# Optimization experiments

Hardware: AMD Instinct MI355X
Metric: run time of the kernel (lower is better)

## Reference

```python
import jax, jax.numpy as jnp
from jax import lax
import numpy as np

D_MODEL = 1024
BATCH = 4
SEQ = 4096
DEPTH = 1

N_MEM = 256
EPS = 1e-6
NEG = -1e30
ML_HEADS = 4
ML_DH = 128
ML_WIDTH = ML_HEADS * ML_DH
ML_CHUNK = 64
ML_CONV = 4
NSA_HEADS = 8
NSA_KV = 2
NSA_DH = 64
NSA_WIDTH = NSA_HEADS * NSA_DH
NSA_KV_WIDTH = NSA_KV * NSA_DH
CMP_LEN = 32
CMP_STRIDE = 16
CMP_HIDDEN = 256
SEL_LEN = 64
SEL_TOP = 16
WINDOW = 512
Q_BLOCK = 128
FORCE_BONUS = 1e3
XA_HEADS = 4
XA_DH = 128
XA_WIDTH = XA_HEADS * XA_DH
N_BRANCH = 3
BRANCH_WIDTH = 512
D_FF = 4 * D_MODEL
IN_SPLITS = (ML_WIDTH, ML_WIDTH, ML_WIDTH, ML_WIDTH, ML_HEADS, ML_HEADS,
             NSA_WIDTH, NSA_KV_WIDTH, NSA_KV_WIDTH, NSA_KV_WIDTH, NSA_KV_WIDTH, NSA_KV_WIDTH, NSA_KV_WIDTH,
             3 * NSA_HEADS, XA_WIDTH, N_BRANCH * D_MODEL)
D_IN = 4 * ML_WIDTH + 2 * ML_HEADS + NSA_WIDTH + 6 * NSA_KV_WIDTH + 3 * NSA_HEADS + XA_WIDTH + N_BRANCH * D_MODEL
ML_F_OFF = 4 * ML_WIDTH + ML_HEADS


def rmsnorm(x, g):
    xf = x.astype(jnp.float32)
    y = xf * lax.rsqrt(jnp.mean(xf * xf, axis=-1, keepdims=True) + EPS)
    return (y * g.astype(jnp.float32)).astype(x.dtype)


def alibi_slopes(n):
    return jnp.asarray(2.0 ** (-8.0 * np.arange(1, n + 1) / n), dtype=jnp.float32)


def causal_dwconv(x, w):
    K = w.shape[0]
    T = x.shape[1]
    xp = jnp.pad(x, ((0, 0), (K - 1, 0), (0, 0)))
    y = xp[:, K - 1:K - 1 + T] * w[0]
    for j in range(1, K):
        y = y + xp[:, K - 1 - j:K - 1 - j + T] * w[j]
    return y


def mlstm_chunkwise(q, k, v, i_pre, f_pre):
    f32 = jnp.float32
    B, T, H, Dh = q.shape
    L = ML_CHUNK
    NC = T // L
    def chunks(a):
        return a.astype(f32).reshape(B, NC, L, H, Dh).transpose(0, 3, 1, 2, 4)
    qc, kc, vc = chunks(q), chunks(k) * (Dh ** -0.5), chunks(v)
    li = i_pre.astype(f32).reshape(B, NC, L, H).transpose(0, 3, 1, 2)
    lf = jax.nn.log_sigmoid(f_pre.astype(f32)).reshape(B, NC, L, H).transpose(0, 3, 1, 2)
    b = jnp.cumsum(lf, axis=-1)
    g = b[..., -1]
    causal = np.tril(np.ones((L, L), dtype=bool))
    logD = jnp.where(causal, b[..., :, None] - b[..., None, :] + li[..., None, :], -jnp.inf)
    w_end = g[..., None] - b + li
    m_loc = jnp.max(w_end, axis=-1)
    e = jnp.exp(w_end - m_loc[..., None])
    A = jnp.einsum('bhcs,bhcsk,bhcsv->bhckv', e, kc, vc)
    nA = jnp.einsum('bhcs,bhcsk->bhck', e, kc)

    def step(carry, xs):
        C, n, m = carry
        g_c, m_c, A_c, nA_c = xs
        m_new = jnp.maximum(g_c + m, m_c)
        a = jnp.exp(g_c + m - m_new)
        bb = jnp.exp(m_c - m_new)
        C_new = a[..., None, None] * C + bb[..., None, None] * A_c
        n_new = a[..., None] * n + bb[..., None] * nA_c
        return (C_new, n_new, m_new), (C, n, m)

    init = (jnp.zeros((B, H, Dh, Dh), f32), jnp.zeros((B, H, Dh), f32), jnp.zeros((B, H), f32))
    xs = (jnp.moveaxis(g, 2, 0), jnp.moveaxis(m_loc, 2, 0), jnp.moveaxis(A, 2, 0), jnp.moveaxis(nA, 2, 0))
    _, (C_prev, n_prev, m_prev) = lax.scan(step, init, xs)
    C_prev = jnp.moveaxis(C_prev, 0, 2)
    n_prev = jnp.moveaxis(n_prev, 0, 2)
    m_prev = jnp.moveaxis(m_prev, 0, 2)
    inter_log = b + m_prev[..., None]
    m_t = jnp.maximum(inter_log, jnp.max(logD, axis=-1))
    S = jnp.einsum('bhctd,bhcsd->bhcts', qc, kc) * jnp.exp(logD - m_t[..., None])
    sc = jnp.exp(inter_log - m_t)
    num = jnp.einsum('bhcts,bhcsv->bhctv', S, vc) + sc[..., None] * jnp.einsum('bhctk,bhckv->bhctv', qc, C_prev)
    den = jnp.sum(S, axis=-1) + sc * jnp.einsum('bhctk,bhck->bhct', qc, n_prev)
    h = num / jnp.maximum(jnp.abs(den), jnp.exp(-m_t))[..., None]
    return h.transpose(0, 2, 3, 1, 4).reshape(B, T, H, Dh)


def compress_blocks(kv, pe, w1, w2):
    B, T, G, dh = kv.shape
    nb = (T - CMP_LEN) // CMP_STRIDE + 1
    idx = np.arange(nb)[:, None] * CMP_STRIDE + np.arange(CMP_LEN)[None, :]
    blk = kv[:, idx] + pe[:, None, :]
    blk = blk.transpose(0, 1, 3, 2, 4).reshape(B, nb, G, CMP_LEN * dh)
    return jax.nn.gelu(blk @ w1) @ w2


def nsa_attention(q, kc, vc, ks, vs, kw, vw, gates):
    f32 = jnp.float32
    B, T, H, dh = q.shape
    G = kc.shape[2]
    R = H // G
    nbc = kc.shape[1]
    nbs = T // SEL_LEN
    topn = min(SEL_TOP, nbs)
    scale = dh ** -0.5
    slopes = alibi_slopes(H).reshape(G, R)
    cmp_end = jnp.asarray(np.arange(nbc) * CMP_STRIDE + CMP_LEN - 1, jnp.int32)
    cs = np.arange(nbc) * CMP_STRIDE
    js = np.arange(nbs) * SEL_LEN
    overlap = jnp.asarray(((cs[:, None] < js[None, :] + SEL_LEN) & (cs[:, None] + CMP_LEN > js[None, :])).astype(np.float32))
    qg = q.astype(f32).reshape(B, T, G, R, dh)
    gg = gates.astype(f32).reshape(B, T, G, R, 3)
    kc = kc.astype(f32)
    vc = vc.astype(f32)
    ks_blk = ks.astype(f32).reshape(B, nbs, SEL_LEN, G, dh).transpose(0, 3, 1, 2, 4)
    vs_blk = vs.astype(f32).reshape(B, nbs, SEL_LEN, G, dh).transpose(0, 3, 1, 2, 4)
    kw_pad = jnp.pad(kw.astype(f32), ((0, 0), (WINDOW, 0), (0, 0), (0, 0)))
    vw_pad = jnp.pad(vw.astype(f32), ((0, 0), (WINDOW, 0), (0, 0), (0, 0)))
    b_ix = jnp.arange(B)[:, None, None, None]
    g_ix = jnp.arange(G)[None, None, :, None]
    blk_ids = jnp.arange(nbs)

    def one_block(c):
        t0 = c * Q_BLOCK
        qb = lax.dynamic_slice_in_dim(qg, t0, Q_BLOCK, axis=1) * scale
        gb = lax.dynamic_slice_in_dim(gg, t0, Q_BLOCK, axis=1)
        tpos = t0 + jnp.arange(Q_BLOCK)
        dist_c = tpos[:, None] - cmp_end[None, :]
        s_c = jnp.einsum('bqgrd,bngd->bqgrn', qb, kc) - slopes[:, :, None] * dist_c[:, None, None, :]
        ok_c = (dist_c >= 0)[:, None, None, :]
        p_c = jax.nn.softmax(jnp.where(ok_c, s_c, NEG), axis=-1) * ok_c
        o_c = jnp.einsum('bqgrn,bngd->bqgrd', p_c, vc)
        imp = jnp.einsum('bqgrn,nj->bqgj', p_c, overlap)
        cur = tpos // SEL_LEN
        sel_ok = (blk_ids[None, :] <= cur[:, None])[:, None, :]
        forced = ((blk_ids[None, :] == 0) | (blk_ids[None, :] == cur[:, None]) | (blk_ids[None, :] == cur[:, None] - 1))[:, None, :]
        score = jnp.where(sel_ok, imp + jnp.where(forced, FORCE_BONUS, 0.0), NEG)
        _, idx = lax.top_k(score, topn)
        k_sel = ks_blk[b_ix, g_ix, idx].reshape(B, Q_BLOCK, G, topn * SEL_LEN, dh)
        v_sel = vs_blk[b_ix, g_ix, idx].reshape(B, Q_BLOCK, G, topn * SEL_LEN, dh)
        kpos = (idx[..., None] * SEL_LEN + jnp.arange(SEL_LEN)).reshape(B, Q_BLOCK, G, topn * SEL_LEN)
        dist_s = tpos[None, :, None, None] - kpos
        s_s = jnp.einsum('bqgrd,bqgkd->bqgrk', qb, k_sel) - slopes[None, None, :, :, None] * dist_s[:, :, :, None, :]
        ok_s = (dist_s >= 0)[:, :, :, None, :]
        p_s = jax.nn.softmax(jnp.where(ok_s, s_s, NEG), axis=-1)
        o_s = jnp.einsum('bqgrk,bqgkd->bqgrd', p_s, v_sel)
        k_win = lax.dynamic_slice_in_dim(kw_pad, t0, Q_BLOCK + WINDOW, axis=1)
        v_win = lax.dynamic_slice_in_dim(vw_pad, t0, Q_BLOCK + WINDOW, axis=1)
        wpos = t0 - WINDOW + jnp.arange(Q_BLOCK + WINDOW)
        dist_w = tpos[:, None] - wpos[None, :]
        ok_w = ((dist_w >= 0) & (dist_w < WINDOW) & (wpos[None, :] >= 0))[:, None, None, :]
        s_w = jnp.einsum('bqgrd,bkgd->bqgrk', qb, k_win) - slopes[:, :, None] * dist_w[:, None, None, :]
        p_w = jax.nn.softmax(jnp.where(ok_w, s_w, NEG), axis=-1)
        o_w = jnp.einsum('bqgrk,bkgd->bqgrd', p_w, v_win)
        return gb[..., 0:1] * o_c + gb[..., 1:2] * o_s + gb[..., 2:3] * o_w

    out = lax.map(one_block, jnp.arange(T // Q_BLOCK))
    return jnp.moveaxis(out, 0, 1).reshape(B, T, H * dh)


def memory_cross_attention(q, mem_n, w_mem_kv):
    f32 = jnp.float32
    B, T, _ = q.shape
    M = mem_n.shape[1]
    kv = mem_n @ w_mem_kv
    mk, mv = jnp.split(kv, 2, axis=-1)
    qh = q.astype(f32).reshape(B, T, XA_HEADS, XA_DH) * (XA_DH ** -0.5)
    mk = mk.astype(f32).reshape(B, M, XA_HEADS, XA_DH)
    mv = mv.astype(f32).reshape(B, M, XA_HEADS, XA_DH)
    p = jax.nn.softmax(jnp.einsum('bthd,bmhd->bhtm', qh, mk), axis=-1)
    return jnp.einsum('bhtm,bmhd->bthd', p, mv).reshape(B, T, XA_WIDTH)


def hybrid_layer(h, mem, g_mix, w_in, b_in, ml_conv, ml_norm_g, cmp_pe, cmp_w1, cmp_w2,
                 g_mem, w_mem_kv, w_branch, w_out, g_ffn, w_ff1, w_ff2):
    f32 = jnp.float32
    B, T, _ = h.shape
    dt = h.dtype
    u = rmsnorm(h, g_mix)
    proj = u @ w_in + b_in
    splits = [int(s) for s in np.cumsum(IN_SPLITS)[:-1]]
    (ml_q, ml_k, ml_v, ml_o, ml_i, ml_f, ns_q, ns_kc, ns_vc, ns_ks, ns_vs, ns_kw, ns_vw,
     ns_g, xa_q, mg) = jnp.split(proj, splits, axis=-1)
    qk = jax.nn.silu(causal_dwconv(jnp.concatenate([ml_q, ml_k], axis=-1), ml_conv))
    mq, mk = jnp.split(qk, 2, axis=-1)
    hml = mlstm_chunkwise(mq.reshape(B, T, ML_HEADS, ML_DH), mk.reshape(B, T, ML_HEADS, ML_DH),
                          ml_v.reshape(B, T, ML_HEADS, ML_DH), ml_i, ml_f)
    hml = (hml * lax.rsqrt(jnp.mean(hml * hml, axis=-1, keepdims=True) + EPS)).reshape(B, T, ML_WIDTH)
    y_ml = (jax.nn.sigmoid(ml_o.astype(f32)) * hml * ml_norm_g.astype(f32)).astype(dt)
    kc = compress_blocks(ns_kc.reshape(B, T, NSA_KV, NSA_DH), cmp_pe[0], cmp_w1[0], cmp_w2[0])
    vc = compress_blocks(ns_vc.reshape(B, T, NSA_KV, NSA_DH), cmp_pe[1], cmp_w1[1], cmp_w2[1])
    y_nsa = nsa_attention(ns_q.reshape(B, T, NSA_HEADS, NSA_DH), kc, vc,
                          ns_ks.reshape(B, T, NSA_KV, NSA_DH), ns_vs.reshape(B, T, NSA_KV, NSA_DH),
                          ns_kw.reshape(B, T, NSA_KV, NSA_DH), ns_vw.reshape(B, T, NSA_KV, NSA_DH),
                          jax.nn.sigmoid(ns_g)).astype(dt)
    y_xa = memory_cross_attention(xa_q, rmsnorm(mem, g_mem), w_mem_kv).astype(dt)
    ys = jnp.stack([y_ml, y_nsa, y_xa], axis=2)
    ups = jnp.einsum('btjc,jcd->btjd', ys, w_branch)
    gates = jax.nn.sigmoid(mg.reshape(B, T, N_BRANCH, D_MODEL))
    merged = jnp.sum(gates * ups, axis=2)
    h = h + merged @ w_out
    a = rmsnorm(h, g_ffn) @ w_ff1
    return h + jnp.square(jax.nn.relu(a)) @ w_ff2


def setup_inputs(seed: int = 0) -> dict:
    key = jax.random.key(seed)
# ... rest of the reference not shown
```

## Files before the change

### kernel.hip

```cpp
#include <hip/hip_runtime.h>
#include <hip/hip_cooperative_groups.h>
#include <cstdio>
namespace cg = cooperative_groups;
#include <stdint.h>

typedef unsigned short bf16_t;
__device__ __forceinline__ float bf2f(bf16_t v) { return __uint_as_float(((unsigned)v) << 16); }
__device__ __forceinline__ bf16_t f2bf(float f) { unsigned u = __float_as_uint(f); return (bf16_t)((u + 0x7fffu + ((u >> 16) & 1u)) >> 16); }

constexpr int NB = 4, T = 4096, M = NB * T, D = 1024, DIN = 6944, FF = 4096;
constexpr float EPS = 1e-6f;
constexpr int C_MLI = 2048, C_NSG = 3336, C_MG = 3872;
constexpr int P_MLQ = 0, P_MLK = 512, P_MLV = 1024, P_MLO = 1536, P_NSQ = 2048, P_KC = 2560, P_VC = 2688, P_KS = 2816, P_VS = 2944, P_KW = 3072, P_VW = 3200, P_XAQ = 3328, PW = 3840;
constexpr size_t MiB = 1u << 20;
constexpr size_t WS_U = 40 * MiB;
constexpr size_t WS_P = 72 * MiB;
constexpr size_t WS_Y = 192 * MiB;
constexpr size_t WS_AFFN = 200 * MiB;
constexpr size_t WS_S32 = 240 * MiB;
constexpr size_t WS_MEMN = 242 * MiB;
constexpr size_t WS_MEMKV = 244 * MiB;
constexpr size_t WS_KC = 246 * MiB;
constexpr size_t WS_VC = 246 * MiB + 512 * 1024;
constexpr size_t WS_NA = 247 * MiB;
constexpr size_t WS_G = 248 * MiB;
constexpr size_t WS_MLOC = 248 * MiB + 4096;
constexpr size_t WS_MPREV = 248 * MiB + 8192;

__device__ __forceinline__ float wave_sum(float v) {
#pragma unroll
    for (int o = 1; o < 64; o <<= 1) v += __shfl_xor(v, o);
    return v;
}
__device__ __forceinline__ float wave_max(float v) {
#pragma unroll
    for (int o = 1; o < 64; o <<= 1) v = fmaxf(v, __shfl_xor(v, o));
    return v;
}

__device__ __forceinline__ float logsig(float x) { return fminf(x, 0.f) - log1pf(__expf(-fabsf(x))); }
namespace pg8 {
#define PG8_LAS __attribute__((address_space(3)))
typedef unsigned short bf16_t;
typedef short bf16x8 __attribute__((ext_vector_type(8)));
typedef float f32x4 __attribute__((ext_vector_type(4)));
typedef unsigned u32x4 __attribute__((ext_vector_type(4)));
constexpr int BM = 256, BK = 64, HALF = 128, HTB = HALF * BK * 2  , STAGE_BYTES = 8 * HTB, NXCD = 8, WGM = 8;

__host__ __device__ __forceinline__ int lds_byte(int r, int c) { const int st = (r >> 4) * 2 + (c >> 5), rr = r & 15, cc = c & 31, ob = rr * 64 + cc * 2; return st * 1024 + (ob ^ (((ob >> 9) & 1) << 5)); }
__host__ __device__ __forceinline__ void stage_rc(int b, int& R, int& C) { const int st = b / 1024, sb = b % 1024, swz = sb ^ (((sb >> 9) & 1) << 5); R = (st >> 1) * 16 + swz / 64; C = (st & 1) * 32 + (swz % 64) / 2; }
__host__ __device__ __forceinline__ int perm32(int rho) { const int n = rho >> 4, i = rho & 15; return 8 * (i >> 2) + 4 * n + (i & 3); }

struct Unit { int pm, pn, j; };
struct Gemm { const bf16_t* A; const bf16_t* Bt; int M, N, K; };

struct StaticOrder {
    int nM, nN, nwg, G, c;
    __host__ __device__ void init(int M, int N, int G_, int c_) { nM = M / BM; nN = N / BM; nwg = nM * nN; G = G_; c = c_; }
    __host__ __device__ bool next(int i, Unit& u) const {
        const long L = (long)i * G + c; if (L >= nwg) return false;
        int wgid = (int)L; { const int q = nwg / NXCD, r = nwg % NXCD, xcd = wgid % NXCD, off = wgid / NXCD; wgid = (xcd < r ? xcd * (q + 1) : r * (q + 1) + (xcd - r) * q) + off; }
        const int nig = WGM * nN, gid = wgid / nig, fm = gid * WGM, gsz = (nM - fm) < WGM ? (nM - fm) : WGM;
        u.pm = fm + ((wgid % nig) % gsz); u.pn = (wgid % nig) / gsz; u.j = 0; return true;
    }
    __device__ __forceinline__ const char* pa(const Gemm& g, const Unit& u, size_t tstep) const { return (const char*)g.A + (size_t)u.pm * tstep; }
    __device__ __forceinline__ const char* pb(const Gemm& g, const Unit& u, size_t tstep) const { return (const char*)g.Bt + (size_t)u.pn * tstep; }
    __device__ __forceinline__ void a_ready(const Unit&) const {}
    __device__ __forceinline__ void done(const Unit&) const {}
};

struct MergeOrder {
    StaticOrder so; size_t sa, sb;
    __device__ __forceinline__ bool next(int i, Unit& u) const { if (i >= 3) return false; const bool ok = so.next(0, u); u.j = i; return ok; }
    __device__ __forceinline__ const char* pa(const Gemm& g, const Unit& u, size_t tstep) const { return (const char*)g.A + (size_t)u.j * sa + (size_t)u.pm * tstep; }
    __device__ __forceinline__ const char* pb(const Gemm& g, const Unit& u, size_t tstep) const { return (const char*)g.Bt + (size_t)u.j * sb + (size_t)u.pn * tstep; }
    __device__ __forceinline__ void a_ready(const Unit&) const {}
    __device__ __forceinline__ void done(const Unit&) const {}
};
typedef float f32x2_t __attribute__((ext_vector_type(2))); typedef __bf16 bf16x2_t __attribute__((ext_vector_type(2)));
__device__ __forceinline__ unsigned cvt_pk_bf16(float lo, float hi) { f32x2_t v = {lo, hi}; bf16x2_t b = __builtin_convertvector(v, bf16x2_t); return __builtin_bit_cast(unsigned, b); }
typedef float f32x2 __attribute__((ext_vector_type(2)));

typedef unsigned u32x2 __attribute__((ext_vector_type(2)));
__device__ __forceinline__ float bflo(unsigned w) { return __uint_as_float(w << 16); }
__device__ __forceinline__ float bfhi(unsigned w) { return __uint_as_float(w & 0xffff0000u); }
template <int ACT> __device__ __forceinline__ f32x4 act4(f32x4 v) {
    if (ACT == 1) { f32x4 o; for (int e = 0; e < 4; ++e) o[e] = __builtin_amdgcn_rcpf(1.f + __expf(-v[e])); return o; }
    if (ACT == 2) { f32x4 o; for (int e = 0; e < 4; ++e) { const float r = fmaxf(v[e], 0.f); o[e] = r * r; } return o; }
    return v;
}
template <int ACT> struct EpiStore {
    static constexpr bool PERM = true, AFTER_DRAIN = false;
    bf16_t* O; const float* bias; float* S32; int ldc, small_pn;
    __device__ __forceinline__ void operator()(const f32x4 (&acc)[2][2][4][2], const Unit& u, int wr, int wc, int fr, int fq) const {
        asm volatile("s_waitcnt vmcnt(0)" ::: "memory");
        const int row0 = u.pm * BM + wr * 64 + fr, col0 = u.pn * BM + wc * 32 + 8 * fq;
        if (u.pn == small_pn) {
            if (wc == 0) {
                const f32x4 b0 = *(const f32x4*)(bias + col0), b1 = *(const f32x4*)(bias + col0 + 4);
#pragma unroll
                for (int ai = 0; ai < 2; ++ai)
#pragma unroll
                    for (int m = 0; m < 4; ++m) { float* rp = S32 + (size_t)(row0 + ai * HALF + m * 16) * 32 + 8 * fq;
                        *(f32x4*)rp = acc[ai][0][m][0] + acc[ai][1][m][0] + b0; *(f32x4*)(rp + 4) = acc[ai][0][m][1] + acc[ai][1][m][1] + b1; }
            }
            return;
        }
        f32x4 bv[2][2];
#pragma unroll
        for (int bj = 0; bj < 2; ++bj)
#pragma unroll
            for (int n = 0; n < 2; ++n) bv[bj][n] = bias ? *(const f32x4*)(bias + col0 + bj * HALF + 4 * n) : (f32x4){0.f, 0.f, 0.f, 0.f};
#pragma unroll
        for (int ai = 0; ai < 2; ++ai)
#pragma unroll
            for (int m = 0; m < 4; ++m) { bf16_t* rowp = O + (size_t)(row0 + ai * HALF + m * 16) * ldc + col0;
#pragma unroll
                for (int bj = 0; bj < 2; ++bj) { const f32x4 v0 = act4<ACT>(acc[ai][bj][m][0] + bv[bj][0]), v1 = act4<ACT>(acc[ai][bj][m][1] + bv[bj][1]);
                    u32x4 w; w.x = cvt_pk_bf16(v0[0], v0[1]); w.y = cvt_pk_bf16(v0[2], v0[3]); w.z = cvt_pk_bf16(v1[0], v1[1]); w.w = cvt_pk_bf16(v1[2], v1[3]);
                    *(u32x4*)(rowp + bj * HALF) = w; } }
    }
};
struct EpiMergeG {
    static constexpr bool PERM = true, AFTER_DRAIN = false;
    const bf16_t* G; bf16_t* Mp; bf16_t* Mb;
    __device__ __forceinline__ void operator()(const f32x4 (&acc)[2][2][4][2], const Unit& u, int wr, int wc, int fr, int fq) const {
        const int j = u.j;
        asm volatile("s_waitcnt vmcnt(0)" ::: "memory");
        const int row0 = u.pm * BM + wr * 64 + fr, col0 = u.pn * BM + wc * 32 + 8 * fq;
        bf16_t* dst = (j < 2) ? Mp : Mb;
#pragma unroll
        for (int ai = 0; ai < 2; ++ai)
#pragma unroll
            for (int m = 0; m < 4; ++m) { const size_t row = (size_t)(row0 + ai * HALF + m * 16);
#pragma unroll
                for (int bj = 0; bj < 2; ++bj) { const int col = col0 + bj * HALF;
                    const u32x4 gw = *(const u32x4*)(G + row * 3072 + j * 1024 + col);
                    f32x4 v0 = (f32x4){bflo(gw.x), bfhi(gw.x), bflo(gw.y), bfhi(gw.y)} * acc[ai][bj][m][0], v1 = (f32x4){bflo(gw.z), bfhi(gw.z), bflo(gw.w), bfhi(gw.w)} * acc[ai][bj][m][1];
                    if (j > 0) { const u32x4 pw = *(const u32x4*)(Mp + row * 1024 + col); v0 += (f32x4){bflo(pw.x), bfhi(pw.x), bflo(pw.y), bfhi(pw.y)}; v1 += (f32x4){bflo(pw.z), bfhi(pw.z), bflo(pw.w), bfhi(pw.w)}; }
                    u32x4 w; w.x = cvt_pk_bf16(v0[0], v0[1]); w.y = cvt_pk_bf16(v0[2], v0[3]); w.z = cvt_pk_bf16(v1[0], v1[1]); w.w = cvt_pk_bf16(v1[2], v1[3]); *(u32x4*)(dst + row * 1024 + col) = w; } }
    }
};
struct EpiResidF {
    static constexpr bool PERM = true, AFTER_DRAIN = false;
    const float* X; float* O;
    __device__ __forceinline__ void operator()(const f32x4 (&acc)[2][2][4][2], const Unit& u, int wr, int wc, int fr, int fq) const {
        asm volatile("s_waitcnt vmcnt(0)" ::: "memory");
        const int row0 = u.pm * BM + wr * 64 + fr, col0 = u.pn * BM + wc * 32 + 8 * fq;
#pragma unroll
        for (int ai = 0; ai < 2; ++ai)
#pragma unroll
            for (int m = 0; m < 4; ++m) { const size_t off = (size_t)(row0 + ai * HALF + m * 16) * 1024 + col0;
#pragma unroll
                for (int bj = 0; bj < 2; ++bj) { const f32x4 x0 = *(const f32x4*)(X + off + bj * HALF), x1 = *(const f32x4*)(X + off + bj * HALF + 4);
                    *(f32x4*)(O + off + bj * HALF) = x0 + acc[ai][bj][m][0]; *(f32x4*)(O + off + bj * HALF + 4) = x1 + acc[ai][bj][m][1]; } }
    }
};
struct EpiResRms {
    static constexpr bool PERM = false, AFTER_DRAIN = true;
    const float* R; float* Hout; float* Nf; bf16_t* Nb; const float* gain; float* xbuf; unsigned* cnt;
    __device__ __forceinline__ void fused(f32x4 (&acc)[2][2][4][2], const Unit& u, int wr, int wc, int fr, int fq, PG8_LAS unsigned char* lds, int wid, int lane) const {
        PG8_LAS float* Pp = (PG8_LAS float*)lds; PG8_LAS float* S = (PG8_LAS float*)(lds + 4096);
        const int col0 = u.pn * BM + wc * 32 + 4 * fq;
#pragma unroll
        for (int ai = 0; ai < 2; ++ai)
#pragma unroll
            for (int m = 0; m < 4; ++m) { const size_t off = (size_t)(u.pm * BM + ai * HALF + wr * 64 + m * 16 + fr) * 1024 + col0; float sq = 0.f;
#pragma unroll
                for (int bj = 0; bj < 2; ++bj)
#pragma unroll
                    for (int n = 0; n < 2; ++n) { const f32x4 v = acc[ai][bj][m][n] + *(const f32x4*)(R + off + bj * HALF + n * 16); acc[ai][bj][m][n] = v; sq += (v[0] * v[0] + v[1] * v[1]) + (v[2] * v[2] + v[3] * v[3]); }
                sq += __shfl_xor(sq, 16); sq += __shfl_xor(sq, 32);
                if (fq == 0) Pp[(ai * HALF + wr * 64 + m * 16 + fr) * 4 + wc] = sq; }
        asm volatile("s_waitcnt lgkmcnt(0)" ::: "memory"); __builtin_amdgcn_s_barrier(); asm volatile("" ::: "memory");
        const int row = wid * 32 + (lane & 31);
        if (lane < 32) { const float tot = (Pp[row * 4 + 0] + Pp[row * 4 + 1]) + (Pp[row * 4 + 2] + Pp[row * 4 + 3]);
            __hip_atomic_store(xbuf + ((size_t)(u.pm * BM + row) * 4 + u.pn), tot, __ATOMIC_RELAXED, __HIP_MEMORY_SCOPE_AGENT); }
        asm volatile("s_waitcnt vmcnt(0)" ::: "memory");
        if (lane == 0) __hip_atomic_fetch_add(cnt + 64 * u.pm, 1u, __ATOMIC_RELAXED, __HIP_MEMORY_SCOPE_AGENT);
        if (wid == 0) { unsigned sp = 0;
            while ((unsigned)__builtin_amdgcn_readfirstlane(__hip_atomic_load(cnt + 64 * u.pm, __ATOMIC_RELAXED, __HIP_MEMORY_SCOPE_AGENT)) < 32u) { __builtin_amdgcn_s_sleep(2); if (++sp > (1u << 22)) break; }
            __builtin_amdgcn_fence(__ATOMIC_ACQUIRE, "agent"); }
        asm volatile("s_waitcnt vmcnt(0) lgkmcnt(0)" ::: "memory"); __builtin_amdgcn_s_barrier(); asm volatile("" ::: "memory");
        if (lane < 32) { const float* slot = xbuf + (size_t)(u.pm * BM + row) * 4; float t = 0.f;
#pragma unroll
            for (int q = 0; q < 4; ++q) t += __hip_atomic_load(slot + q, __ATOMIC_RELAXED, __HIP_MEMORY_SCOPE_AGENT);
            S[row] = rsqrtf(t * (1.0f / 1024.0f) + 1e-6f); }
        asm volatile("s_waitcnt lgkmcnt(0)" ::: "memory"); __builtin_amdgcn_s_barrier(); asm volatile("" ::: "memory");
        f32x4 gv[2][2];
#pragma unroll
        for (int bj = 0; bj < 2; ++bj)
#pragma unroll
            for (int n = 0; n < 2; ++n) gv[bj][n] = *(const f32x4*)(gain + col0 + bj * HALF + n * 16);
// ... 632 lines not shown
        for (int vb = 0; vb < 4; ++vb) { const int v = (vb0 + vb) * 16 + i; const float o = bf2f(ov[vb][r]);
            Yml[(m0 + t) * 512 + h * 128 + v] = f2bf(__builtin_amdgcn_rcpf(1.f + __expf(-o)) * hv[vb][r] * rinv * ng[vb]); } }
    __syncthreads();
}
}

namespace cmpr {
using nsa::bf16x8; using nsa::f32x4; using nsa::u32x4; using nsa::mfma16; using nsa::pkbf;
constexpr int RSX = 144, L_X = 0, L_PE = 272 * RSX  , L_H = L_PE + 8192, RSH = 528;
__device__ __forceinline__ void unit(NLAS char* lds, const bf16_t* P, const float* pe, const bf16_t* W1t, const bf16_t* W2t, bf16_t* KC, bf16_t* VC, int u) {
    const int tid = threadIdx.x, lane = tid & 63, w = __builtin_amdgcn_readfirstlane(tid >> 6), i = lane & 15, g = lane >> 4;
    const int nt = u & 15, gq = (u >> 4) & 1, b = (u >> 5) & 3, kv = u >> 7;
    const int pcol = (kv ? P_VC : P_KC) + gq * 64, tok0 = 256 * nt;
    for (int ch = tid; ch < 272 * 8; ch += 512) { const int row = ch >> 3, c8 = (ch & 7) * 8, tok = tok0 + row;
        u32x4 v = (u32x4){0u, 0u, 0u, 0u}; if (tok < T) v = *(const u32x4*)(P + ((size_t)b * T + tok) * PW + pcol + c8);
        *(NLAS u32x4*)(lds + L_X + row * RSX + c8 * 2) = v; }
    for (int e = tid; e < 2048; e += 512) ((NLAS float*)(lds + L_PE))[e] = pe[kv * 2048 + e];
    __syncthreads();
    f32x4 acc[2]; acc[0] = (f32x4){0.f, 0.f, 0.f, 0.f}; acc[1] = acc[0];
    const bf16_t* wb = W1t + ((size_t)kv * 256 + 32 * w + i) * 2048 + 8 * g;
#define CMPR_LOAD(dst, k0_) { _Pragma("unroll") for (int kk = 0; kk < 8; ++kk) { dst[kk][0] = *(const bf16x8*)(wb + 32 * ((k0_) + kk)); dst[kk][1] = *(const bf16x8*)(wb + 16 * 2048 + 32 * ((k0_) + kk)); } }
#define CMPR_COMP(src, k0_) { _Pragma("unroll") for (int kk = 0; kk < 8; ++kk) { const int ks = (k0_) + kk, l = ks >> 1, dh = ks & 1; \
            const u32x4 raw = *(const NLAS u32x4*)(lds + L_X + (16 * i + l) * RSX + dh * 64 + 16 * g); \
            const NLAS float* pp = (const NLAS float*)(lds + L_PE) + l * 64 + dh * 32 + 8 * g; const f32x4 p0 = *(const NLAS f32x4*)pp, p1 = *(const NLAS f32x4*)(pp + 4); \
            u32x4 a; a.x = pkbf(pg8::bflo(raw.x) + p0[0], pg8::bfhi(raw.x) + p0[1]); a.y = pkbf(pg8::bflo(raw.y) + p0[2], pg8::bfhi(raw.y) + p0[3]); \
            a.z = pkbf(pg8::bflo(raw.z) + p1[0], pg8::bfhi(raw.z) + p1[1]); a.w = pkbf(pg8::bflo(raw.w) + p1[2], pg8::bfhi(raw.w) + p1[3]); \
            const bf16x8 af = __builtin_bit_cast(bf16x8, a); \
            acc[0] = mfma16(af, src[kk][0], acc[0]); acc[1] = mfma16(af, src[kk][1], acc[1]); } }
    { bf16x8 bA[8][2], bB[8][2];
      CMPR_LOAD(bA, 0)
#pragma unroll 1
      for (int k0 = 0; k0 < 64; k0 += 16) { CMPR_LOAD(bB, k0 + 8) CMPR_COMP(bA, k0) if (k0 + 16 < 64) CMPR_LOAD(bA, k0 + 16) CMPR_COMP(bB, k0 + 8) } }
#undef CMPR_LOAD
#undef CMPR_COMP
#pragma unroll
    for (int cb = 0; cb < 2; ++cb)
#pragma unroll
        for (int r = 0; r < 4; ++r) { const float x = acc[cb][r], uu = 0.7978845608028654f * (x + 0.044715f * x * x * x); const float gl = x * __builtin_amdgcn_rcpf(1.f + __expf(-2.f * uu));
            *(NLAS bf16_t*)(lds + L_H + (4 * g + r) * RSH + (32 * w + cb * 16 + i) * 2) = f2bf(gl); }
    __syncthreads();
    if (w < 4) { f32x4 o = (f32x4){0.f, 0.f, 0.f, 0.f}; const bf16_t* w2 = W2t + ((size_t)kv * 64 + 16 * w + i) * 256 + 8 * g;
#pragma unroll
        for (int ks = 0; ks < 8; ++ks) o = mfma16(*(const NLAS bf16x8*)(lds + L_H + i * RSH + (32 * ks + 8 * g) * 2), *(const bf16x8*)(w2 + 32 * ks), o);
        bf16_t* dst = (kv ? VC : KC);
#pragma unroll
        for (int r = 0; r < 4; ++r) dst[((size_t)(b * 256 + 16 * nt + 4 * g + r) * 2 + gq) * 64 + 16 * w + i] = f2bf(o[r]); }
    __syncthreads();
}
}

#define LAS __attribute__((address_space(3)))
constexpr int NTHREADS = 512, LDS_BYTES = 147456;
constexpr size_t WS_WIN = 1 * MiB, WS_WG = 9 * MiB, WS_WBR = 15 * MiB, WS_WOUT = 18 * MiB, WS_WFF1 = 20 * MiB, WS_WFF2 = 28 * MiB, WS_WMKV = 36 * MiB, WS_WC1 = 38 * MiB;
constexpr size_t WS_BIASP = 249 * MiB, WS_XCH = 250 * MiB;
#define XB_TMO      128
#define XB_XCNT(j)  (256  + 64 * (j))
#define XB_XSUB(j)  (1280 + 64 * (j))
#define XB_XGEN(j)  (2304 + 64 * (j))
#define XB_TOP      3328
#define XB_TOPGEN   3392
#define XCD_BAR_WORDS 3456
#define XB_SPIN_CAP (1u << 18)

__device__ __forceinline__ unsigned xb_ld(unsigned* p)              { return __hip_atomic_load(p, __ATOMIC_RELAXED, __HIP_MEMORY_SCOPE_AGENT); }
__device__ __forceinline__ unsigned xb_add(unsigned* p, unsigned v) { return __hip_atomic_fetch_add(p, v, __ATOMIC_RELAXED, __HIP_MEMORY_SCOPE_AGENT); }
__device__ __forceinline__ unsigned xb_xcc_id() { return (unsigned)__builtin_amdgcn_s_getreg((3 << 11) | 20) & 0xFu; }
#define XB_SPIN(cond, bar) do { unsigned _sp = 0; while (cond) { __builtin_amdgcn_s_sleep(1); \
    if ((++_sp & 255u) == 0u) { if (xb_ld(&(bar)[XB_TMO])) break; if (_sp > XB_SPIN_CAP) { atomicAdd(&(bar)[XB_TMO], 1u); break; } } } } while (0)

struct XcdBarrier {
    unsigned* bar; unsigned x;
    volatile LAS unsigned* st;
};

__device__ __forceinline__ XcdBarrier xcd_barrier_post(unsigned* bar, volatile LAS unsigned* st) {
    XcdBarrier b; b.bar = bar; b.x = xb_xcc_id(); b.st = st;
    if (threadIdx.x == 0) (void)xb_add(&bar[XB_XCNT(b.x)], 1u);
    return b;
}
__device__ __forceinline__ void xcd_barrier_complete(unsigned* bar, unsigned x, unsigned& nloc, unsigned& nx) {
    const unsigned G = gridDim.x * gridDim.y * gridDim.z;
    unsigned sum, cnt, mine, sp = 0u;
    for (;;) {
        sum = 0u; cnt = 0u; mine = 0u;
#pragma unroll
        for (unsigned j = 0; j < 16; ++j) { const unsigned c = xb_ld(&bar[XB_XCNT(j)]); sum += c; cnt += (c > 0u) ? 1u : 0u; mine = (j == x) ? c : mine; }
        if (sum == G) break;
        __builtin_amdgcn_s_sleep(1);
        if ((++sp & 255u) == 0u) { if (xb_ld(&bar[XB_TMO])) break; if (sp > XB_SPIN_CAP) { atomicAdd(&bar[XB_TMO], 1u); break; } }
    }
    nloc = mine > 0u ? mine : 1u; nx = cnt > 0u ? cnt : 1u;
}

__device__ __forceinline__ void xcd_barrier(const XcdBarrier& b) {
    asm volatile("s_waitcnt vmcnt(0)" ::: "memory");
    __syncthreads();
    if (threadIdx.x == 0) {
        unsigned* bar = b.bar;
        __builtin_amdgcn_s_waitcnt(0);
        unsigned nloc = b.st[0], nx = b.st[1];
        if (nloc == 0u) { xcd_barrier_complete(bar, b.x, nloc, nx); b.st[0] = nloc; b.st[1] = nx; }
        const unsigned old = xb_add(&bar[XB_XSUB(b.x)], 1u);
        const unsigned gen = old / nloc;
        if (old + 1u == (gen + 1u) * nloc) {
            __builtin_amdgcn_fence(__ATOMIC_RELEASE, "agent");
            asm volatile("s_waitcnt vmcnt(0)" ::: "memory");
            const unsigned og = xb_add(&bar[XB_TOP], 1u);
            const unsigned tg = og / nx;
            if (og + 1u == (tg + 1u) * nx) xb_add(&bar[XB_TOPGEN], 1u);
            else XB_SPIN(xb_ld(&bar[XB_TOPGEN]) == tg, bar);
            __builtin_amdgcn_fence(__ATOMIC_ACQUIRE, "agent");
            xb_add(&bar[XB_XGEN(b.x)], 1u);
            asm volatile("s_waitcnt vmcnt(0)" ::: "memory");
        } else {
            XB_SPIN(xb_ld(&bar[XB_XGEN(b.x)]) == gen, bar);
            __builtin_amdgcn_fence(__ATOMIC_ACQUIRE, "agent");
            asm volatile("s_waitcnt vmcnt(0)" ::: "memory");
        }
    }
    __syncthreads();
}

struct Args { const float* in[18]; float* out; unsigned char* ws; int ph_lo, ph_hi; };
__device__ __forceinline__ unsigned pk2(float lo, float hi) { return (unsigned)f2bf(lo) | ((unsigned)f2bf(hi) << 16); }
typedef unsigned v4u __attribute__((ext_vector_type(4)));
typedef float f32x4 __attribute__((ext_vector_type(4)));
__device__ __forceinline__ void tr_item(const float* W, int ld, int ncols, int K, bf16_t* WT, int row_off, LAS float* scr, int item, int lane) {
    const int nblk = ncols / 32, kb = item / nblk, nb = item % nblk, k0 = 64 * kb, n0 = 32 * nb;
#pragma unroll 8
    for (int i = 0; i < 32; ++i) { const int kk = 2 * i + (lane >> 5); scr[kk * 33 + (lane & 31)] = W[(size_t)(k0 + kk) * ld + n0 + (lane & 31)]; }
    asm volatile("s_waitcnt lgkmcnt(0)" ::: "memory");
    const int c = lane & 7;
#pragma unroll
    for (int j = 0; j < 4; ++j) { const int n = (lane >> 3) + 8 * j; const LAS float* s = scr + (8 * c) * 33 + n;
        v4u o; o.x = pk2(s[0 * 33], s[1 * 33]); o.y = pk2(s[2 * 33], s[3 * 33]); o.z = pk2(s[4 * 33], s[5 * 33]); o.w = pk2(s[6 * 33], s[7 * 33]);
        *(v4u*)(WT + (size_t)(row_off + n0 + n) * K + k0 + 8 * c) = o; }
    asm volatile("s_waitcnt lgkmcnt(0)" ::: "memory");
}
__device__ __forceinline__ void rms_row_wave(const float* xrow, const float* g, bf16_t* orow, int lane) {
    const f32x4* xr = (const f32x4*)xrow + lane; const f32x4* gr = (const f32x4*)g + lane;
    f32x4 v[4]; float s = 0.f;
#pragma unroll
    for (int j = 0; j < 4; ++j) { v[j] = xr[64 * j]; s += (v[j].x * v[j].x + v[j].y * v[j].y) + (v[j].z * v[j].z + v[j].w * v[j].w); }
    const float r = rsqrtf(wave_sum(s) * (1.f / D) + EPS);
    unsigned long long* o8 = (unsigned long long*)orow + lane;
#pragma unroll
    for (int j = 0; j < 4; ++j) { const f32x4 gg = gr[64 * j]; o8[64 * j] = (unsigned long long)pk2(v[j].x * r * gg.x, v[j].y * r * gg.y) | ((unsigned long long)pk2(v[j].z * r * gg.z, v[j].w * r * gg.w) << 32); }
}
__device__ __forceinline__ int small_src_col(int c) { return c < 8 ? C_MLI + c : C_NSG + (c - 8); }
__global__ void __launch_bounds__(NTHREADS, 2) mega(Args a) {
    extern __shared__ __attribute__((aligned(16))) unsigned char lds_raw[];
    char* lds = (char*)lds_raw;
    LAS unsigned char* lds3 = (LAS unsigned char*)lds_raw;
    const float* x = a.in[0]; const float* mem = a.in[1]; const float* g_mix = a.in[2]; const float* w_in = a.in[3];
    const float* b_in = a.in[4]; const float* ml_conv = a.in[5]; const float* ml_norm_g = a.in[6]; const float* cmp_pe = a.in[7];
    const float* cmp_w1 = a.in[8]; const float* cmp_w2 = a.in[9]; const float* g_mem = a.in[10]; const float* w_mem_kv = a.in[11];
    const float* w_branch = a.in[12]; const float* w_out = a.in[13]; const float* g_ffn = a.in[14]; const float* w_ff1 = a.in[15];
    const float* w_ff2 = a.in[16]; const float* g_final = a.in[17];
    char* ws = (char*)a.ws; float* out = a.out;
    bf16_t* U = (bf16_t*)(ws + WS_U); bf16_t* P = (bf16_t*)(ws + WS_P);
    bf16_t* Yml = (bf16_t*)(ws + WS_Y); bf16_t* Ynsa = Yml + (size_t)M * 512; bf16_t* Yxa = Ynsa + (size_t)M * 512;
    float* S32 = (float*)(ws + WS_S32); bf16_t* MEMN = (bf16_t*)(ws + WS_MEMN); bf16_t* MEMKV = (bf16_t*)(ws + WS_MEMKV);
    bf16_t* KC = (bf16_t*)(ws + WS_KC); bf16_t* VC = (bf16_t*)(ws + WS_VC);
    float* NA = (float*)(ws + WS_NA); float* Gc = (float*)(ws + WS_G); float* Mloc = (float*)(ws + WS_MLOC); float* Mprev = (float*)(ws + WS_MPREV);
    bf16_t* Abuf = (bf16_t*)out;
    bf16_t* GATES = P; bf16_t* MERGED = U; bf16_t* AFFN = (bf16_t*)(ws + WS_AFFN); bf16_t* HBUF = P;
    bf16_t* Wi = (bf16_t*)(ws + WS_WIN); bf16_t* Wg = (bf16_t*)(ws + WS_WG); bf16_t* Wbr = (bf16_t*)(ws + WS_WBR); bf16_t* Wo = (bf16_t*)(ws + WS_WOUT);
    bf16_t* Wf1 = (bf16_t*)(ws + WS_WFF1); bf16_t* Wf2 = (bf16_t*)(ws + WS_WFF2); bf16_t* Wmkv = (bf16_t*)(ws + WS_WMKV);
    float* biasP = (float*)(ws + WS_BIASP); bf16_t* Wc1 = (bf16_t*)(ws + WS_WC1); bf16_t* Wc2 = (bf16_t*)(ws + WS_BIASP + 65536);
    const int tid = threadIdx.x, lane = tid & 63, wave = __builtin_amdgcn_readfirstlane(tid >> 6);
    const int G = gridDim.x, bid = blockIdx.x;
    const int lo = a.ph_lo, hi = a.ph_hi;
    volatile LAS unsigned* xbst = (volatile LAS unsigned*)(lds3 + LDS_BYTES - 64);
    if (tid < 2) xbst[tid] = 0u;
    __syncthreads();
    const XcdBarrier bar = xcd_barrier_post((unsigned*)ws, xbst);
#define PHASE(k) if (lo <= (k) && (k) < hi)
#define SEAM(k) if (lo <= (k) && (k) + 1 < hi) xcd_barrier(bar)
    PHASE(0) {
        LAS float* scr = (LAS float*)(lds3 + wave * 16384);
        const int gw = bid * 8 + wave, NGW = G * 8;
        constexpr int I0 = 16 * 64, I1 = 16 * 40, I2 = 16 * 16, I3 = 16 * 96, I4 = 8 * 32, I5 = 16 * 32, I6 = 16 * 128, I7 = 64 * 32, I8 = 16 * 32;
        constexpr int I9 = 32 * 8, I10 = 4 * 2;
        constexpr int NITEMS = I0 + I1 + I2 + I3 + 3 * I4 + I5 + I6 + I7 + I8 + 2 * I9 + 2 * I10;
        for (int it = gw; it < NITEMS; it += NGW) {
            int r = it;
            if (r < I0) { tr_item(w_in, DIN, 2048, 1024, Wi, 0, scr, r, lane); continue; } r -= I0;
            if (r < I1) { tr_item(w_in + 2056, DIN, 1280, 1024, Wi, 2048, scr, r, lane); continue; } r -= I1;
            if (r < I2) { tr_item(w_in + 3360, DIN, 512, 1024, Wi, 3328, scr, r, lane); continue; } r -= I2;
            if (r < I3) { tr_item(w_in + C_MG, DIN, 3072, 1024, Wg, 0, scr, r, lane); continue; } r -= I3;
            if (r < 3 * I4) { const int j = r / I4; tr_item(w_branch + (size_t)j * 512 * 1024, 1024, 1024, 512, Wbr + (size_t)j * 1024 * 512, 0, scr, r % I4, lane); continue; } r -= 3 * I4;
            if (r < I5) { tr_item(w_out, 1024, 1024, 1024, Wo, 0, scr, r, lane); continue; } r -= I5;
            if (r < I6) { tr_item(w_ff1, FF, FF, 1024, Wf1, 0, scr, r, lane); continue; } r -= I6;
            if (r < I7) { tr_item(w_ff2, 1024, 1024, FF, Wf2, 0, scr, r, lane); continue; } r -= I7;
            if (r < I8) { tr_item(w_mem_kv, 1024, 1024, 1024, Wmkv, 0, scr, r, lane); continue; } r -= I8;
            if (r < 2 * I9) { const int kv = r / I9; tr_item(cmp_w1 + (size_t)kv * 2048 * 256, 256, 256, 2048, Wc1 + (size_t)kv * 256 * 2048, 0, scr, r % I9, lane); continue; } r -= 2 * I9;
            { const int kv = r / I10; tr_item(cmp_w2 + (size_t)kv * 256 * 64, 64, 64, 256, Wc2 + (size_t)kv * 64 * 256, 0, scr, r % I10, lane); }
        }
        for (int i = bid * NTHREADS + tid; i < 256 * 1024; i += G * NTHREADS) { const int r = i >> 10, k = i & 1023; bf16_t v = 0;
            if (r < 32) v = f2bf(w_in[(size_t)k * DIN + small_src_col(r)]);
            else if (r >= 128 && r < 160) { const float w = w_in[(size_t)k * DIN + small_src_col(r - 128)]; v = f2bf(w - bf2f(f2bf(w))); }
            Wi[(size_t)(3840 + r) * 1024 + k] = v; }
        for (int c = bid * NTHREADS + tid; c < 4096; c += G * NTHREADS) { float v = 0.f;
            if (c < 2048) v = b_in[c]; else if (c < 3328) v = b_in[c + 8]; else if (c < 3840) v = b_in[c + 32]; else if (c < 3872) v = b_in[small_src_col(c - 3840)];
            biasP[c] = v; }
        for (int m = gw; m < M; m += NGW) rms_row_wave(x + (size_t)m * D, g_mix, U + (size_t)m * D, lane);
        for (int m = gw; m < 1024; m += NGW) rms_row_wave(mem + (size_t)m * D, g_mem, MEMN + (size_t)m * D, lane);
    }
    SEAM(0);
    PHASE(1) {
        { pg8::Gemm g{U, Wi, M, 4096, D}; pg8::StaticOrder S; S.init(M, 4096, G, bid);
          pg8::EpiStore<0> E{P, biasP, S32, PW, 15};
          pg8::gemm_phase<pg8::EpiStore<0>, pg8::StaticOrder, true, true>(lds3, g, S, E); }
    }
    SEAM(1);
    PHASE(2) { for (int tl_ = bid; tl_ < 256; tl_ += G) xa::memkv_tile(MEMN, Wmkv, MEMKV, tl_);
               for (int ci = bid; ci < 1024; ci += G) ml::m1_unit((NLAS char*)lds_raw, P, ml_conv, S32, Abuf, NA, Gc, Mloc, ci);
               for (int u = bid; u < 256; u += G) cmpr::unit((NLAS char*)lds_raw, P, cmp_pe, Wc1, Wc2, KC, VC, u);
    }
    SEAM(2);
    PHASE(3) { unsigned* m2cnt = (unsigned*)ws + 12288;
               ml::m2_items(Abuf, NA, Gc, Mloc, Mprev);
               asm volatile("s_waitcnt vmcnt(0)" ::: "memory"); __syncthreads();
               if (tid == 0) { __builtin_amdgcn_fence(__ATOMIC_RELEASE, "agent"); asm volatile("s_waitcnt vmcnt(0)" ::: "memory"); __hip_atomic_fetch_add(m2cnt, 1u, __ATOMIC_RELAXED, __HIP_MEMORY_SCOPE_AGENT); }
               nsa::phase((NLAS char*)lds_raw, P, S32, KC, VC, Ynsa);
               xa::phase((NLAS char*)lds_raw, P, MEMKV, Yxa);
               if (tid == 0) { unsigned sp = 0; while (__hip_atomic_load(m2cnt, __ATOMIC_RELAXED, __HIP_MEMORY_SCOPE_AGENT) < (unsigned)G) { __builtin_amdgcn_s_sleep(2); if (++sp > (1u << 22)) break; }
                               __builtin_amdgcn_fence(__ATOMIC_ACQUIRE, "agent"); asm volatile("s_waitcnt vmcnt(0)" ::: "memory"); }
               __syncthreads();
               for (int ci = bid; ci < 1024; ci += G) ml::m3_unit((NLAS char*)lds_raw, P, ml_conv, S32, Abuf, NA, Mprev, ml_norm_g, Yml, ci); }
    SEAM(4);
    PHASE(5) { pg8::Gemm g{U, Wg, M, 3072, D}; pg8::StaticOrder S; S.init(M, 3072, G, bid);
               pg8::EpiStore<1> E{GATES, b_in + C_MG, nullptr, 3072, -1};
               pg8::gemm_phase<pg8::EpiStore<1>, pg8::StaticOrder, true, true>(lds3, g, S, E); }
    SEAM(5);
    PHASE(6) { pg8::Gemm g{Yml, Wbr, M, 1024, 512}; pg8::MergeOrder S; S.so.init(M, 1024, G, bid); S.sa = (size_t)M * 512 * 2; S.sb = (size_t)1024 * 512 * 2;
               pg8::EpiMergeG E{GATES, (bf16_t*)out, MERGED};
               pg8::gemm_phase<pg8::EpiMergeG, pg8::MergeOrder, true, true>(lds3, g, S, E); }
    SEAM(6);
    PHASE(7) { pg8::Gemm g{MERGED, Wo, M, 1024, D}; pg8::StaticOrder S; S.init(M, 1024, G, bid);
               pg8::EpiResRms E{x, out, nullptr, AFFN, g_ffn, (float*)(ws + WS_XCH), (unsigned*)ws + 4096};
               pg8::gemm_phase<pg8::EpiResRms, pg8::StaticOrder, false, true>(lds3, g, S, E); }
    SEAM(7);
    PHASE(9) { pg8::Gemm g{AFFN, Wf1, M, FF, D}; pg8::StaticOrder S; S.init(M, FF, G, bid);
               pg8::EpiStore<2> E{HBUF, nullptr, nullptr, FF, -1};
               pg8::gemm_phase<pg8::EpiStore<2>, pg8::StaticOrder, true, true>(lds3, g, S, E); }
    SEAM(9);
    PHASE(10) { pg8::Gemm g{HBUF, Wf2, M, 1024, FF}; pg8::StaticOrder S; S.init(M, 1024, G, bid);
                pg8::EpiResRms E{out, nullptr, out, nullptr, g_final, (float*)(ws + WS_XCH + 262144), (unsigned*)ws + 4096 + 4096};
                pg8::gemm_phase<pg8::EpiResRms, pg8::StaticOrder, false, true>(lds3, g, S, E); }
}
constexpr int N_PHASES = 12;
#ifndef MK_PER_PHASE
#define MK_PER_PHASE 0
#endif
extern "C" void kernel_launch(void* const* d_in, const int* in_sizes, int n_in, void* d_out, int out_size, void* d_ws, size_t ws_size, hipStream_t stream) {
    static int grid = 0;
    if (grid == 0) {
        int dev = 0, cus = 0, per_cu = 0;
        (void)hipGetDevice(&dev); (void)hipDeviceGetAttribute(&cus, hipDeviceAttributeMultiprocessorCount, dev);
        (void)hipFuncSetAttribute((const void*)mega, hipFuncAttributeMaxDynamicSharedMemorySize, LDS_BYTES);
        (void)hipOccupancyMaxActiveBlocksPerMultiprocessor(&per_cu, (const void*)mega, NTHREADS, LDS_BYTES);
        if (per_cu < 1) { fprintf(stderr, "occupancy query says %d blocks/CU\n", per_cu); per_cu = 1; }
        grid = cus * 1;
        (void)hipGetLastError();
    }
    (void)hipMemsetAsync(d_ws, 0, 65536, stream);
    Args a{};
    for (int i = 0; i < 18; ++i) a.in[i] = (const float*)d_in[i];
    a.out = (float*)d_out; a.ws = (unsigned char*)d_ws;
#if MK_PER_PHASE
    for (int p = 0; p < N_PHASES; ++p) { a.ph_lo = p; a.ph_hi = p + 1; void* args[] = {&a};
        (void)hipLaunchCooperativeKernel((const void*)mega, dim3(grid), dim3(NTHREADS), args, LDS_BYTES, stream); }
#else
    a.ph_lo = 0; a.ph_hi = N_PHASES; void* args[] = {&a};
    hipError_t e = hipLaunchCooperativeKernel((const void*)mega, dim3(grid), dim3(NTHREADS), args, LDS_BYTES, stream);
    if (e != hipSuccess) fprintf(stderr, "cooperative launch failed: %s (grid %d)\n", hipGetErrorString(e), grid);
#endif
}
```

Baseline: 1.036 ms.

## Replace grid-wide seams in GEMM tail with per-row-panel group barriers

When the grid has 256 blocks, the grid-wide XCD barriers between the tail GEMM phases (gates, branch merge, out-proj, FFN1, FFN2) are replaced by 4-block group barriers keyed on bid&63, assuming each group owns the same row panel under StaticOrder. If all four blocks share an XCD, the release fence is skipped. To support this, the workspace is reshuffled: gates use a 4096 pitch, merged partials use a 2048 pitch, and AFFN and MEMN are aliased into U and the output buffer. The goal is less global barrier wait and smaller workspace footprint. It depends on the row partitioning assumption being correct and risks data races if it is not.

```diff
diff --git a/kernel.hip b/kernel.hip
--- a/kernel.hip
+++ b/kernel.hip
@@ -15,17 +15,15 @@
 constexpr size_t MiB = 1u << 20;
 constexpr size_t WS_U = 40 * MiB;
 constexpr size_t WS_P = 72 * MiB;
-constexpr size_t WS_Y = 192 * MiB;
-constexpr size_t WS_AFFN = 200 * MiB;
-constexpr size_t WS_S32 = 240 * MiB;
-constexpr size_t WS_MEMN = 242 * MiB;
-constexpr size_t WS_MEMKV = 244 * MiB;
-constexpr size_t WS_KC = 246 * MiB;
-constexpr size_t WS_VC = 246 * MiB + 512 * 1024;
-constexpr size_t WS_NA = 247 * MiB;
-constexpr size_t WS_G = 248 * MiB;
-constexpr size_t WS_MLOC = 248 * MiB + 4096;
-constexpr size_t WS_MPREV = 248 * MiB + 8192;
+constexpr size_t WS_Y = 200 * MiB;
+constexpr size_t WS_S32 = 248 * MiB;
+constexpr size_t WS_MEMKV = 250 * MiB;
+constexpr size_t WS_KC = 252 * MiB;
+constexpr size_t WS_VC = 252 * MiB + 512 * 1024;
+constexpr size_t WS_NA = 253 * MiB;
+constexpr size_t WS_G = 253 * MiB + 512 * 1024;
+constexpr size_t WS_MLOC = 253 * MiB + 512 * 1024 + 4096;
+constexpr size_t WS_MPREV = 253 * MiB + 512 * 1024 + 8192;
 
 __device__ __forceinline__ float wave_sum(float v) {
 #pragma unroll
@@ -128,17 +126,17 @@
         const int j = u.j;
         asm volatile("s_waitcnt vmcnt(0)" ::: "memory");
         const int row0 = u.pm * BM + wr * 64 + fr, col0 = u.pn * BM + wc * 32 + 8 * fq;
-        bf16_t* dst = (j < 2) ? Mp : Mb;
+        bf16_t* dst = (j < 2) ? Mp : Mb; constexpr size_t mpitch = 2048;
 #pragma unroll
         for (int ai = 0; ai < 2; ++ai)
 #pragma unroll
             for (int m = 0; m < 4; ++m) { const size_t row = (size_t)(row0 + ai * HALF + m * 16);
 #pragma unroll
                 for (int bj = 0; bj < 2; ++bj) { const int col = col0 + bj * HALF;
-                    const u32x4 gw = *(const u32x4*)(G + row * 3072 + j * 1024 + col);
+                    const u32x4 gw = *(const u32x4*)(G + row * 4096 + j * 1024 + col);
                     f32x4 v0 = (f32x4){bflo(gw.x), bfhi(gw.x), bflo(gw.y), bfhi(gw.y)} * acc[ai][bj][m][0], v1 = (f32x4){bflo(gw.z), bfhi(gw.z), bflo(gw.w), bfhi(gw.w)} * acc[ai][bj][m][1];
-                    if (j > 0) { const u32x4 pw = *(const u32x4*)(Mp + row * 1024 + col); v0 += (f32x4){bflo(pw.x), bfhi(pw.x), bflo(pw.y), bfhi(pw.y)}; v1 += (f32x4){bflo(pw.z), bfhi(pw.z), bflo(pw.w), bfhi(pw.w)}; }
-                    u32x4 w; w.x = cvt_pk_bf16(v0[0], v0[1]); w.y = cvt_pk_bf16(v0[2], v0[3]); w.z = cvt_pk_bf16(v1[0], v1[1]); w.w = cvt_pk_bf16(v1[2], v1[3]); *(u32x4*)(dst + row * 1024 + col) = w; } }
+                    if (j > 0) { const u32x4 pw = *(const u32x4*)(Mp + row * mpitch + col); v0 += (f32x4){bflo(pw.x), bfhi(pw.x), bflo(pw.y), bfhi(pw.y)}; v1 += (f32x4){bflo(pw.z), bfhi(pw.z), bflo(pw.w), bfhi(pw.w)}; }
+                    u32x4 w; w.x = cvt_pk_bf16(v0[0], v0[1]); w.y = cvt_pk_bf16(v0[2], v0[3]); w.z = cvt_pk_bf16(v1[0], v1[1]); w.w = cvt_pk_bf16(v1[2], v1[3]); *(u32x4*)(dst + row * ((j < 2) ? mpitch : (size_t)1024) + col) = w; } }
     }
 };
 struct EpiResidF {
@@ -877,7 +875,7 @@
 #define LAS __attribute__((address_space(3)))
 constexpr int NTHREADS = 512, LDS_BYTES = 147456;
 constexpr size_t WS_WIN = 1 * MiB, WS_WG = 9 * MiB, WS_WBR = 15 * MiB, WS_WOUT = 18 * MiB, WS_WFF1 = 20 * MiB, WS_WFF2 = 28 * MiB, WS_WMKV = 36 * MiB, WS_WC1 = 38 * MiB;
-constexpr size_t WS_BIASP = 249 * MiB, WS_XCH = 250 * MiB;
+constexpr size_t WS_BIASP = 253 * MiB + 768 * 1024, WS_XCH = 254 * MiB;
 #define XB_TMO      128
 #define XB_XCNT(j)  (256  + 64 * (j))
 #define XB_XSUB(j)  (1280 + 64 * (j))
@@ -946,6 +944,16 @@
     __syncthreads();
 }
 
+__device__ __forceinline__ void group_barrier(unsigned* gc, unsigned target, bool light) {
+    asm volatile("s_waitcnt vmcnt(0)" ::: "memory"); __syncthreads();
+    if (threadIdx.x == 0) {
+        if (!light) { __builtin_amdgcn_fence(__ATOMIC_RELEASE, "agent"); asm volatile("s_waitcnt vmcnt(0)" ::: "memory"); }
+        __hip_atomic_fetch_add(gc, 1u, __ATOMIC_RELAXED, __HIP_MEMORY_SCOPE_AGENT);
+        unsigned sp = 0; while (__hip_atomic_load(gc, __ATOMIC_RELAXED, __HIP_MEMORY_SCOPE_AGENT) < target) { __builtin_amdgcn_s_sleep(1); if (++sp > (1u << 22)) break; }
+        __builtin_amdgcn_fence(__ATOMIC_ACQUIRE, "agent"); asm volatile("s_waitcnt vmcnt(0)" ::: "memory");
+    }
+    __syncthreads();
+}
 struct Args { const float* in[18]; float* out; unsigned char* ws; int ph_lo, ph_hi; };
 __device__ __forceinline__ unsigned pk2(float lo, float hi) { return (unsigned)f2bf(lo) | ((unsigned)f2bf(hi) << 16); }
 typedef unsigned v4u __attribute__((ext_vector_type(4)));
@@ -985,11 +993,11 @@
     char* ws = (char*)a.ws; float* out = a.out;
     bf16_t* U = (bf16_t*)(ws + WS_U); bf16_t* P = (bf16_t*)(ws + WS_P);
     bf16_t* Yml = (bf16_t*)(ws + WS_Y); bf16_t* Ynsa = Yml + (size_t)M * 512; bf16_t* Yxa = Ynsa + (size_t)M * 512;
-    float* S32 = (float*)(ws + WS_S32); bf16_t* MEMN = (bf16_t*)(ws + WS_MEMN); bf16_t* MEMKV = (bf16_t*)(ws + WS_MEMKV);
+    float* S32 = (float*)(ws + WS_S32); bf16_t* MEMN = (bf16_t*)out + (size_t)16 * 1024 * 1024;     bf16_t* MEMKV = (bf16_t*)(ws + WS_MEMKV);
     bf16_t* KC = (bf16_t*)(ws + WS_KC); bf16_t* VC = (bf16_t*)(ws + WS_VC);
     float* NA = (float*)(ws + WS_NA); float* Gc = (float*)(ws + WS_G); float* Mloc = (float*)(ws + WS_MLOC); float* Mprev = (float*)(ws + WS_MPREV);
     bf16_t* Abuf = (bf16_t*)out;
-    bf16_t* GATES = P; bf16_t* MERGED = U; bf16_t* AFFN = (bf16_t*)(ws + WS_AFFN); bf16_t* HBUF = P;
+    bf16_t* GATES = P; bf16_t* MERGED = U; bf16_t* AFFN = U; bf16_t* HBUF = P;
     bf16_t* Wi = (bf16_t*)(ws + WS_WIN); bf16_t* Wg = (bf16_t*)(ws + WS_WG); bf16_t* Wbr = (bf16_t*)(ws + WS_WBR); bf16_t* Wo = (bf16_t*)(ws + WS_WOUT);
     bf16_t* Wf1 = (bf16_t*)(ws + WS_WFF1); bf16_t* Wf2 = (bf16_t*)(ws + WS_WFF2); bf16_t* Wmkv = (bf16_t*)(ws + WS_WMKV);
     float* biasP = (float*)(ws + WS_BIASP); bf16_t* Wc1 = (bf16_t*)(ws + WS_WC1); bf16_t* Wc2 = (bf16_t*)(ws + WS_BIASP + 65536);
@@ -1000,6 +1008,7 @@
     if (tid < 2) xbst[tid] = 0u;
     __syncthreads();
     const XcdBarrier bar = xcd_barrier_post((unsigned*)ws, xbst);
+    if (tid == 0) __hip_atomic_store((unsigned*)ws + 12544 + bid, xb_xcc_id() + 1u, __ATOMIC_RELAXED, __HIP_MEMORY_SCOPE_AGENT);
 #define PHASE(k) if (lo <= (k) && (k) < hi)
 #define SEAM(k) if (lo <= (k) && (k) + 1 < hi) xcd_barrier(bar)
     PHASE(0) {
@@ -1055,22 +1064,29 @@
                __syncthreads();
                for (int ci = bid; ci < 1024; ci += G) ml::m3_unit((NLAS char*)lds_raw, P, ml_conv, S32, Abuf, NA, Mprev, ml_norm_g, Yml, ci); }
     SEAM(4);
+    const bool panel_sync = (G == 256);
+    unsigned* gcnt = (unsigned*)ws + 13312 + 16 * (bid & 63);
+    bool light = false;
+    if (panel_sync) { unsigned x0 = 0, same = 1;
+        for (int k = 0; k < 4; ++k) { const unsigned xv = __hip_atomic_load((unsigned*)ws + 12544 + (bid & 63) + 64 * k, __ATOMIC_RELAXED, __HIP_MEMORY_SCOPE_AGENT); if (k == 0) x0 = xv; same &= (xv == x0 && xv != 0u) ? 1u : 0u; }
+        light = __builtin_amdgcn_readfirstlane(same) != 0; }
+#define PSEAM(k, n) if (lo <= (k) && (k) + 1 < hi) { if (panel_sync) group_barrier(gcnt, 4u * (n), light); else xcd_barrier(bar); }
     PHASE(5) { pg8::Gemm g{U, Wg, M, 3072, D}; pg8::StaticOrder S; S.init(M, 3072, G, bid);
-               pg8::EpiStore<1> E{GATES, b_in + C_MG, nullptr, 3072, -1};
+               pg8::EpiStore<1> E{GATES, b_in + C_MG, nullptr, 4096, -1};
                pg8::gemm_phase<pg8::EpiStore<1>, pg8::StaticOrder, true, true>(lds3, g, S, E); }
-    SEAM(5);
+    PSEAM(5, 1);
     PHASE(6) { pg8::Gemm g{Yml, Wbr, M, 1024, 512}; pg8::MergeOrder S; S.so.init(M, 1024, G, bid); S.sa = (size_t)M * 512 * 2; S.sb = (size_t)1024 * 512 * 2;
                pg8::EpiMergeG E{GATES, (bf16_t*)out, MERGED};
                pg8::gemm_phase<pg8::EpiMergeG, pg8::MergeOrder, true, true>(lds3, g, S, E); }
-    SEAM(6);
+    PSEAM(6, 2);
     PHASE(7) { pg8::Gemm g{MERGED, Wo, M, 1024, D}; pg8::StaticOrder S; S.init(M, 1024, G, bid);
                pg8::EpiResRms E{x, out, nullptr, AFFN, g_ffn, (float*)(ws + WS_XCH), (unsigned*)ws + 4096};
                pg8::gemm_phase<pg8::EpiResRms, pg8::StaticOrder, false, true>(lds3, g, S, E); }
-    SEAM(7);
+    PSEAM(7, 3);
     PHASE(9) { pg8::Gemm g{AFFN, Wf1, M, FF, D}; pg8::StaticOrder S; S.init(M, FF, G, bid);
                pg8::EpiStore<2> E{HBUF, nullptr, nullptr, FF, -1};
                pg8::gemm_phase<pg8::EpiStore<2>, pg8::StaticOrder, true, true>(lds3, g, S, E); }
-    SEAM(9);
+    PSEAM(9, 4);
     PHASE(10) { pg8::Gemm g{HBUF, Wf2, M, 1024, FF}; pg8::StaticOrder S; S.init(M, 1024, G, bid);
                 pg8::EpiResRms E{out, nullptr, out, nullptr, g_final, (float*)(ws + WS_XCH + 262144), (unsigned*)ws + 4096 + 4096};
                 pg8::gemm_phase<pg8::EpiResRms, pg8::StaticOrder, false, true>(lds3, g, S, E); }
```

New measurement: 1.025 ms. No clear change (-1.0%).
